# Kernel optimization log

Measured on AMD Instinct MI355X. Metric: run time of the kernel, lower is better.

Reference implementation:

```python
"""Two-layer hybrid causal decoder trunk.

Layer 0 (even): one combined input projection split into (A) a multi-scale causal pooling mixer
(4 channel groups, trailing windows 2/4/8/16, cumulative-sum means minus the token, per-group
linear map, per-channel scale) and (B) stick-breaking attention (8 heads, sigmoid break
probabilities, log-space stick products, strictly causal, swept in 128-query blocks). Outputs are
concatenated into one output projection.
Layer 1 (odd): gated DeltaNet (8 heads, short causal conv on q/k/v, L2-normed q/k, per-head decay,
chunked delta rule, gated RMSNorm output).
Every layer: pre-RMSNorm ConvFFN (gated MLP, causal depthwise conv width 3 between up-projection and
activation), then a per-layer input embedding p[i] projected to D_MODEL, gated by a sigmoid of the
residual stream and added. Final RMSNorm.

Inputs: x (BATCH, SEQ, D_MODEL) float32, p (DEPTH, BATCH, SEQ, 256) float32, plus weights.
Output: (BATCH, SEQ, D_MODEL).
"""
import jax, jax.numpy as jnp
from jax import lax
import numpy as np

D_MODEL = 1024
BATCH = 8
SEQ = 4096
DEPTH = 2

PLE_DIM = 256
MIX_WIDTH = D_MODEL
POOL_WIDTH = MIX_WIDTH // 2
POOL_WINDOWS = (2, 4, 8, 16)
N_POOL_GROUPS = len(POOL_WINDOWS)
POOL_GROUP_DIM = POOL_WIDTH // N_POOL_GROUPS
SB_WIDTH = MIX_WIDTH - POOL_WIDTH
SB_HEAD_DIM = 64
SB_HEADS = SB_WIDTH // SB_HEAD_DIM
SB_BLOCK = 128
GDN_HEAD_DIM = 128
GDN_HEADS = MIX_WIDTH // GDN_HEAD_DIM
GDN_CONV = 4
GDN_CHUNK = 64
FFN_DIM = 2816
FFN_CONV = 3
EPS = 1e-6
N_EVEN = (DEPTH + 1) // 2
N_ODD = DEPTH // 2
EVEN_IN = POOL_WIDTH + 3 * SB_WIDTH
ODD_IN = 4 * MIX_WIDTH + 2 * GDN_HEADS


def rmsnorm(x, gain):
    xf = x.astype(jnp.float32)
    y = xf * lax.rsqrt(jnp.mean(xf * xf, axis=-1, keepdims=True) + EPS)
    return (y * gain.astype(jnp.float32)).astype(x.dtype)


def l2norm(x):
    return x * lax.rsqrt(jnp.sum(x * x, axis=-1, keepdims=True) + EPS)


def causal_dwconv(x, w):
    K = w.shape[0]
    T = x.shape[1]
    xp = jnp.pad(x, ((0, 0), (K - 1, 0), (0, 0)))
    return sum(xp[:, i:i + T] * w[i] for i in range(K))


def pool_mixer(u, pool_w, pool_scale):
    B, T, _ = u.shape
    ug = u.reshape(B, T, N_POOL_GROUPS, POOL_GROUP_DIM).astype(jnp.float32)
    cs = jnp.pad(jnp.cumsum(ug, axis=1), ((0, 0), (1, 0), (0, 0), (0, 0)))
    t = jnp.arange(T)
    win = jnp.array(POOL_WINDOWS, dtype=jnp.int32)
    start = jnp.maximum(t[:, None] + 1 - win[None, :], 0)
    g_idx = jnp.arange(N_POOL_GROUPS)[None, :]
    window_sum = cs[:, 1:] - cs[:, start, g_idx]
    count = (t[:, None] + 1 - start).astype(jnp.float32)
    y = window_sum / count[None, :, :, None] - ug
    y = jnp.einsum('btgc,gcd->btgd', y, pool_w.astype(jnp.float32))
    return (y.reshape(B, T, POOL_WIDTH) * pool_scale.astype(jnp.float32)).astype(u.dtype)


def stick_breaking_attention(q, k, v):
    T = q.shape[2]
    scale = SB_HEAD_DIM ** -0.5
    vf = v.astype(jnp.float32)
    outs = []
    for blk in range(T // SB_BLOCK):
        q0 = blk * SB_BLOCK
        end = q0 + SB_BLOCK
        z = jnp.einsum('bhqd,bhkd->bhqk', q[:, :, q0:end], k[:, :, :end]).astype(jnp.float32) * scale
        q_pos = q0 + jnp.arange(SB_BLOCK)
        k_pos = jnp.arange(end)
        valid = k_pos[None, :] < q_pos[:, None]
        log_1m = jnp.where(valid, jax.nn.log_sigmoid(-z), 0.0)
        log_keep = lax.cumsum(log_1m, axis=3, reverse=True) - log_1m
        a = jnp.where(valid, jnp.exp(jax.nn.log_sigmoid(z) + log_keep), 0.0)
        outs.append(jnp.einsum('bhqk,bhkd->bhqd', a, vf[:, :, :end]))
    return jnp.concatenate(outs, axis=2).astype(v.dtype)


def gated_delta_rule_chunked(q, k, v, g, beta):
    B, H, T, dk = q.shape
    dv = v.shape[-1]
    n = T // GDN_CHUNK
    q = q * dk ** -0.5

    def chunks(a):
        return a.reshape(B, H, n, GDN_CHUNK, *a.shape[3:])

    q, k, v, g, beta = chunks(q), chunks(k), chunks(v), chunks(g), chunks(beta)
    gc = jnp.cumsum(g, axis=-1)
    idx = jnp.arange(GDN_CHUNK)
    incl = idx[:, None] >= idx[None, :]
    strict = idx[:, None] > idx[None, :]
    decay = jnp.where(incl, jnp.exp(jnp.where(incl, gc[..., :, None] - gc[..., None, :], 0.0)), 0.0)
    k_beta = k * beta[..., None]
    a_mat = jnp.where(strict, jnp.einsum('bhncd,bhnsd->bhncs', k_beta, k) * decay, 0.0)
    rhs = jnp.concatenate([v * beta[..., None], k_beta * jnp.exp(gc)[..., None]], axis=-1)
    sol = lax.linalg.triangular_solve(jnp.eye(GDN_CHUNK, dtype=a_mat.dtype) + a_mat, rhs,
                                      left_side=True, lower=True, unit_diagonal=True)
    u, w = sol[..., :dv], sol[..., dv:]
    qk = jnp.einsum('bhncd,bhnsd->bhncs', q, k) * decay
    q_dec = q * jnp.exp(gc)[..., None]
    k_dec = k * jnp.exp(gc[..., -1:] - gc)[..., None]
    g_last = jnp.exp(gc[..., -1])
    xs = (jnp.moveaxis(qk, 2, 0), jnp.moveaxis(u, 2, 0), jnp.moveaxis(w, 2, 0),
          jnp.moveaxis(q_dec, 2, 0), jnp.moveaxis(k_dec, 2, 0), jnp.moveaxis(g_last, 2, 0))

    def step(state, inp):
        qk_c, u_c, w_c, q_c, k_c, gl = inp
        v_new = u_c - jnp.einsum('bhcd,bhde->bhce', w_c, state)
        o = jnp.einsum('bhcd,bhde->bhce', q_c, state) + jnp.einsum('bhcs,bhse->bhce', qk_c, v_new)
        state = state * gl[..., None, None] + jnp.einsum('bhcd,bhce->bhde', k_c, v_new)
        return state, o

    s0 = jnp.zeros((B, H, dk, dv), jnp.float32)
    _, o = lax.scan(step, s0, xs)
    return jnp.moveaxis(o, 0, 2).reshape(B, H, T, dv)


def even_mixer(h, w_in, pool_w, pool_scale, w_out):
    B, T, _ = h.shape
    proj = h @ w_in
    u, q, k, v = jnp.split(proj, [POOL_WIDTH, POOL_WIDTH + SB_WIDTH, POOL_WIDTH + 2 * SB_WIDTH], axis=-1)
    pool_out = pool_mixer(u, pool_w, pool_scale)

    def heads(a):
        return a.reshape(B, T, SB_HEADS, SB_HEAD_DIM).transpose(0, 2, 1, 3)

    attn = stick_breaking_attention(heads(q), heads(k), heads(v))
    attn = attn.transpose(0, 2, 1, 3).reshape(B, T, SB_WIDTH)
    return jnp.concatenate([pool_out, attn], axis=-1) @ w_out


def odd_mixer(h, w_in, conv_w, a_log, dt_bias, norm_w, w_out):
    B, T, _ = h.shape
    proj = h @ w_in
    qkv, z, b, a = jnp.split(proj, [3 * MIX_WIDTH, 4 * MIX_WIDTH, 4 * MIX_WIDTH + GDN_HEADS], axis=-1)
    qkv = jax.nn.silu(causal_dwconv(qkv, conv_w))
    q, k, v = jnp.split(qkv, 3, axis=-1)

    def heads(x_):
        return x_.reshape(B, T, GDN_HEADS, GDN_HEAD_DIM).transpose(0, 2, 1, 3).astype(jnp.float32)

    q, k, v = l2norm(heads(q)), l2norm(heads(k)), heads(v)
    beta = jax.nn.sigmoid(b.astype(jnp.float32)).transpose(0, 2, 1)
    g = (-jnp.exp(a_log.astype(jnp.float32))
         * jax.nn.softplus(a.astype(jnp.float32) + dt_bias.astype(jnp.float32))).transpose(0, 2, 1)
    o = gated_delta_rule_chunked(q, k, v, g, beta).transpose(0, 2, 1, 3)
    o = o * lax.rsqrt(jnp.mean(o * o, axis=-1, keepdims=True) + EPS) * norm_w.astype(jnp.float32)
    o = o * jax.nn.silu(z.reshape(B, T, GDN_HEADS, GDN_HEAD_DIM).astype(jnp.float32))
    return o.reshape(B, T, MIX_WIDTH).astype(h.dtype) @ w_out


def conv_ffn(h, w_up, conv_w, w_down):
    up = causal_dwconv(h @ w_up, conv_w)
    gate, val = jnp.split(up, 2, axis=-1)
    return (jax.nn.silu(gate) * val) @ w_down


def setup_inputs(seed: int = 0) -> dict:
    key = jax.random.key(seed)
    ks = jax.random.split(key, 24)
    f32 = jnp.float32

    def dense(k_, shape, fan_in):
        return jax.random.normal(k_, shape, f32) * fan_in ** -0.5

    def gain(k_, shape):
        return 1.0 + 0.02 * jax.random.normal(k_, shape, f32)

    dt = jnp.exp(jax.random.uniform(ks[11], (N_ODD, GDN_HEADS), f32, np.log(1e-3), np.log(1e-1)))
    return {
        'x': jax.random.normal(ks[0], (BATCH, SEQ, D_MODEL), f32),
        'p': jax.random.normal(ks[1], (DEPTH, BATCH, SEQ, PLE_DIM), f32),
        'mix_norm_e': gain(ks[2], (N_EVEN, D_MODEL)),
        'w_in_e': dense(ks[3], (N_EVEN, D_MODEL, EVEN_IN), D_MODEL),
        'pool_w': dense(ks[4], (N_EVEN, N_POOL_GROUPS, POOL_GROUP_DIM, POOL_GROUP_DIM), POOL_GROUP_DIM),
        'pool_scale': 1.0 + 0.1 * jax.random.normal(ks[5], (N_EVEN, POOL_WIDTH), f32),
        'w_out_e': dense(ks[6], (N_EVEN, MIX_WIDTH, D_MODEL), MIX_WIDTH),
        'mix_norm_o': gain(ks[7], (N_ODD, D_MODEL)),
        'w_in_o': dense(ks[8], (N_ODD, D_MODEL, ODD_IN), D_MODEL),
        'conv_qkv_o': dense(ks[9], (N_ODD, GDN_CONV, 3 * MIX_WIDTH), GDN_CONV),
        'a_log_o': jnp.log(jax.random.uniform(ks[10], (N_ODD, GDN_HEADS), f32, 1.0, 16.0)),
        'dt_bias_o': dt + jnp.log(-jnp.expm1(-dt)),
        'gdn_norm_o': gain(ks[12], (N_ODD, GDN_HEAD_DIM)),
        'w_out_o': dense(ks[13], (N_ODD, MIX_WIDTH, D_MODEL), MIX_WIDTH),
        'ffn_norm': gain(ks[14], (DEPTH, D_MODEL)),
        'w_up': dense(ks[15], (DEPTH, D_MODEL, 2 * FFN_DIM), D_MODEL),
        'ffn_conv': dense(ks[16], (DEPTH, FFN_CONV, 2 * FFN_DIM), FFN_CONV),
        'w_down': dense(ks[17], (DEPTH, FFN_DIM, D_MODEL), FFN_DIM),
        'ple_norm': gain(ks[18], (DEPTH, D_MODEL)),
        'w_ple_gate': dense(ks[19], (DEPTH, D_MODEL, D_MODEL), D_MODEL),
        'w_ple': dense(ks[20], (DEPTH, PLE_DIM, D_MODEL), PLE_DIM),
        'final_norm': gain(ks[21], (D_MODEL,)),
    }


def reference(x, p, mix_norm_e, w_in_e, pool_w, pool_scale, w_out_e,
              mix_norm_o, w_in_o, conv_qkv_o, a_log_o, dt_bias_o, gdn_norm_o, w_out_o,
              ffn_norm, w_up, ffn_conv, w_down, ple_norm, w_ple_gate, w_ple, final_norm):
    for i in range(DEPTH):
        j = i // 2
        if i % 2 == 0:
            x = x + even_mixer(rmsnorm(x, mix_norm_e[j]), w_in_e[j], pool_w[j], pool_scale[j], w_out_e[j])
        else:
            x = x + odd_mixer(rmsnorm(x, mix_norm_o[j]), w_in_o[j], conv_qkv_o[j], a_log_o[j],
                              dt_bias_o[j], gdn_norm_o[j], w_out_o[j])
        x = x + conv_ffn(rmsnorm(x, ffn_norm[i]), w_up[i], ffn_conv[i], w_down[i])
        gate = jax.nn.sigmoid(rmsnorm(x, ple_norm[i]) @ w_ple_gate[i])
        x = x + (p[i] @ w_ple[i]) * gate
    return rmsnorm(x, final_norm)
```

## Files before the change

### kernel.hip

```cpp
#include <hip/hip_runtime.h>
#include <hip/hip_cooperative_groups.h>
#include <stdint.h>
#include <cstdio>
namespace cg = cooperative_groups;

#ifndef REP_PHASE
#define REP_PHASE -1
#endif
#ifndef MULTI_LAUNCH
#define MULTI_LAUNCH 0
#endif

#define DI __device__ __forceinline__
typedef unsigned short bf16_t;
typedef short bf16x8 __attribute__((ext_vector_type(8)));
typedef float f32x4 __attribute__((ext_vector_type(4)));
typedef float f32x2 __attribute__((ext_vector_type(2)));
typedef float f32x16 __attribute__((ext_vector_type(16)));
typedef unsigned u32x4 __attribute__((ext_vector_type(4)));
typedef unsigned u32x2 __attribute__((ext_vector_type(2)));
typedef __bf16 hbf2 __attribute__((ext_vector_type(2)));

DI unsigned pk2(float lo, float hi) { f32x2 v = {lo, hi}; hbf2 r = __builtin_convertvector(v, hbf2); return __builtin_bit_cast(unsigned, r); }
DI bf16_t f2bf(float x) { return (bf16_t)(pk2(x, 0.f) & 0xffffu); }
// ... 358 lines not shown
      const int row = m0 + 64 * wr + 16 * m + fr;
      const float rs = rsqrtf(ssc[row] * (1.f / 1024.f) + EPSF);
#pragma unroll
      for (int q = 0; q < 4; ++q) {
        const int col = n0 + 128 * wc + 32 * q + 8 * fq;
        const f32x4 v0 = acc[m][2 * q] * rs, v1 = acc[m][2 * q + 1] * rs;
        u32x4 o = {pk2(sigmoidf_(v0.x), sigmoidf_(v0.y)), pk2(sigmoidf_(v0.z), sigmoidf_(v0.w)), pk2(sigmoidf_(v1.x), sigmoidf_(v1.y)), pk2(sigmoidf_(v1.z), sigmoidf_(v1.w))};
        *(u32x4*)(gate + (size_t)row * 1024 + col) = o;
      }
    }
  }
}

DI void phase_ple_add(const P& p, int layer, float* ssn, unsigned char* smem, int tid) {
  GEMM_IDS
  bf16_t* xb = (bf16_t*)(p.ws + OFF_XB);
  const bf16_t* wp = (const bf16_t*)(p.ws + OFF_WT_PLE) + (size_t)layer * 1024 * 256;
  const bf16_t* pb = (const bf16_t*)(p.ws + OFF_PB) + (size_t)layer * 32768 * 256;
  const bf16_t* gate = (const bf16_t*)(p.ws + OFF_GATE);
  float* x = p.out;
  for (int i = blockIdx.x; i < 256 * 4; i += gridDim.x) {
    int mt, nt; tile_decode(i, 256, 4, mt, nt);
    const int m0 = mt * 128, n0 = nt * 256;
    const bf16_t* pa = pb + (size_t)(m0 + lrow) * 256;
    f32x4 acc[4][8]; zero_acc8(acc);
    gemm_core(acc, pa, pa + 64 * 256, wp + (size_t)(n0 + permrow(lrow)) * 256, 64 * 256, 8, smem, tid);
    EPI_IDS
#pragma unroll
    for (int m = 0; m < 4; ++m) {
      const int row = m0 + 64 * wr + 16 * m + fr;
      float s = 0.f;
#pragma unroll
      for (int q = 0; q < 4; ++q) {
        const int col = n0 + 128 * wc + 32 * q + 8 * fq;
        const u32x4 gp = *(const u32x4*)(gate + (size_t)row * 1024 + col);
        const f32x4 g0 = {bflo(gp.x), bfhi(gp.x), bflo(gp.y), bfhi(gp.y)}, g1 = {bflo(gp.z), bfhi(gp.z), bflo(gp.w), bfhi(gp.w)};
        const f32x4 v0 = *(const f32x4*)(x + (size_t)row * 1024 + col) + acc[m][2 * q] * g0;
        const f32x4 v1 = *(const f32x4*)(x + (size_t)row * 1024 + col + 4) + acc[m][2 * q + 1] * g1;
        *(f32x4*)(x + (size_t)row * 1024 + col) = v0;
        *(f32x4*)(x + (size_t)row * 1024 + col + 4) = v1;
        u32x4 o = {pk2(v0.x, v0.y), pk2(v0.z, v0.w), pk2(v1.x, v1.y), pk2(v1.z, v1.w)};
        *(u32x4*)(xb + (size_t)row * 1024 + col) = o;
        s += v0.x * v0.x + v0.y * v0.y + v0.z * v0.z + v0.w * v0.w + v1.x * v1.x + v1.y * v1.y + v1.z * v1.z + v1.w * v1.w;
      }
      s += __shfl_xor(s, 16); s += __shfl_xor(s, 32);
      if (fq == 0) atomicAdd(ssn + row, s);
      __builtin_amdgcn_sched_barrier(0);
    }
  }
}

DI void phase_in_o(const P& p, int qi, unsigned char* smem, int tid) {
  GEMM_IDS
  const bf16_t* xb = (const bf16_t*)(p.ws + OFF_XB); const bf16_t* wt = (const bf16_t*)(p.ws + OFF_WT_INO);
  const float* ssc = (const float*)(p.ws + OFF_SS) + 3 * NTOK;
  bf16_t* qkv = (bf16_t*)(p.ws + OFF_QKV); float* gb = (float*)(p.ws + OFF_GB);
  const float* a_log = p.in[10]; const float* dt_bias = p.in[11];
  for (int i = blockIdx.x; i < 64 * 13; i += gridDim.x) {
    int mt, nt; tile_decode(i, 64, 13, mt, nt);
    const int mq0 = mt * 128, m0 = qi * 8192 + mq0, n0 = nt * 256;
    const bf16_t* pa = xb + (size_t)(m0 + lrow) * 1024;
    f32x4 acc[4][8]; zero_acc8(acc);
    gemm_core(acc, pa, pa + 64 * 1024, wt + (size_t)(n0 + permrow(lrow)) * 1024, 64 * 1024, 32, smem, tid);
    EPI_IDS
#pragma unroll
    for (int m = 0; m < 4; ++m) {
      const int rl = 64 * wr + 16 * m + fr;
      const float rs = rsqrtf(ssc[m0 + rl] * (1.f / 1024.f) + EPSF);
      if (nt < 12) {
#pragma unroll
        for (int q = 0; q < 4; ++q) {
          const int col = n0 + 128 * wc + 32 * q + 8 * fq;
          const f32x4 v0 = acc[m][2 * q] * rs, v1 = acc[m][2 * q + 1] * rs;
          u32x4 o = {pk2(v0.x, v0.y), pk2(v0.z, v0.w), pk2(v1.x, v1.y), pk2(v1.z, v1.w)};
          *(u32x4*)(qkv + (size_t)(mq0 + rl) * 3072 + col) = o;
        }
      } else if (wc == 0 && fq < 2) {
        const f32x4 v0 = acc[m][0] * rs, v1 = acc[m][1] * rs;
        float o[8];
#pragma unroll
        for (int j = 0; j < 8; ++j) {
          const float vv = j < 4 ? v0[j] : v1[j - 4];
          if (fq == 0) o[j] = sigmoidf_(vv);
          else {
            const float xx = vv + dt_bias[j];
            const float sp = fmaxf(xx, 0.f) + log1pf(__expf(-fabsf(xx)));
            o[j] = -__expf(a_log[j]) * sp;
          }
        }
        float* gp = gb + (size_t)(m0 + rl) * 16 + 8 * fq;
        *(f32x4*)gp = (f32x4){o[0], o[1], o[2], o[3]}; *(f32x4*)(gp + 4) = (f32x4){o[4], o[5], o[6], o[7]};
      }
    }
  }
}

DI void phase_z_gate(const P& p, unsigned char* smem, int tid) {
  GEMM_IDS
  const bf16_t* xb = (const bf16_t*)(p.ws + OFF_XB); const bf16_t* wt = (const bf16_t*)(p.ws + OFF_WT_Z);
  const float* ssc = (const float*)(p.ws + OFF_SS) + 3 * NTOK;
  const bf16_t* ob_in = (const bf16_t*)(p.ws + OFF_UT);
  bf16_t* ob = (bf16_t*)(p.ws + OFF_OB);
  const float* nw = p.in[12];
  for (int i = blockIdx.x; i < 256 * 4; i += gridDim.x) {
    int mt, nt; tile_decode(i, 256, 4, mt, nt);
    const int m0 = mt * 128, n0 = nt * 256;
    const bf16_t* pa = xb + (size_t)(m0 + lrow) * 1024;
    f32x4 acc[4][8]; zero_acc8(acc);
    gemm_core(acc, pa, pa + 64 * 1024, wt + (size_t)(n0 + permrow(lrow)) * 1024, 64 * 1024, 32, smem, tid);
    EPI_IDS
    const int hd = 2 * nt + wc;
#pragma unroll
    for (int m = 0; m < 4; ++m) {
      const int row = m0 + 64 * wr + 16 * m + fr;
      const int chunk = ((row >> 12) * 8 + hd) * 64 + ((row & 4095) >> 6);
      const bf16_t* op = ob_in + (size_t)chunk * 8192 + (row & 63) * 64 + 8 * fq;
      u32x4 ov[4];
      float s = 0.f;
#pragma unroll
      for (int q = 0; q < 4; ++q) {
        ov[q] = *(const u32x4*)(op + (q >> 1) * 4096 + 32 * (q & 1));
        const float a0 = bflo(ov[q].x), a1 = bfhi(ov[q].x), a2 = bflo(ov[q].y), a3 = bfhi(ov[q].y), a4 = bflo(ov[q].z), a5 = bfhi(ov[q].z), a6 = bflo(ov[q].w), a7 = bfhi(ov[q].w);
        s += a0 * a0 + a1 * a1 + a2 * a2 + a3 * a3 + a4 * a4 + a5 * a5 + a6 * a6 + a7 * a7;
      }
      s += __shfl_xor(s, 16); s += __shfl_xor(s, 32);
      const float on = rsqrtf(s * (1.f / 128.f) + EPSF);
      const float rs = rsqrtf(ssc[row] * (1.f / 1024.f) + EPSF);
#pragma unroll
      for (int q = 0; q < 4; ++q) {
        const int cl = 32 * q + 8 * fq;
        const f32x4 z0 = acc[m][2 * q] * rs, z1 = acc[m][2 * q + 1] * rs;
        const f32x4 w0 = *(const f32x4*)(nw + cl), w1 = *(const f32x4*)(nw + cl + 4);
        const f32x4 o0 = {bflo(ov[q].x), bfhi(ov[q].x), bflo(ov[q].y), bfhi(ov[q].y)}, o1 = {bflo(ov[q].z), bfhi(ov[q].z), bflo(ov[q].w), bfhi(ov[q].w)};
        float r[8];
#pragma unroll
        for (int j = 0; j < 4; ++j) { r[j] = o0[j] * on * w0[j] * siluf_(z0[j]); r[4 + j] = o1[j] * on * w1[j] * siluf_(z1[j]); }
        u32x4 o = {pk2(r[0], r[1]), pk2(r[2], r[3]), pk2(r[4], r[5]), pk2(r[6], r[7])};
        *(u32x4*)(ob + (size_t)row * 1024 + n0 + 128 * wc + cl) = o;
      }
      __builtin_amdgcn_sched_barrier(0);
    }
  }
}

#ifndef DUMMY_MODE
#define DUMMY_MODE -1
#endif
DI void phase_dummy(const P& p, int mode, unsigned char* smem, int tid) {
  GEMM_IDS
  const bf16_t* xb = (const bf16_t*)(p.ws + OFF_XB);
  const bf16_t* wg = (const bf16_t*)(p.ws + OFF_WT_PLEG);
  for (int i = blockIdx.x; i < 256 * 4; i += gridDim.x) {
    int mt, nt; tile_decode(i, 256, 4, mt, nt);
    if (mode == 1) { mt = 0; nt = 0; }
    if (mode == 2) { mt = blockIdx.x & 255; nt = 0; }
    const int m0 = mt * 128, n0 = nt * 256;
    const bf16_t* pa = xb + (size_t)(m0 + lrow) * 1024;
    f32x4 acc[4][8]; zero_acc8(acc);
    gemm_core(acc, pa, pa + 64 * 1024, wg + (size_t)(n0 + lrow) * 1024, 64 * 1024, 32, smem, tid);
    EPI_IDS
    float s = 0.f;
#pragma unroll
    for (int m = 0; m < 4; ++m)
#pragma unroll
      for (int n = 0; n < 8; ++n) s += acc[m][n].x + acc[m][n].y + acc[m][n].z + acc[m][n].w;
    if (s == 123456.789f) ((float*)(p.ws + OFF_GL))[0] = s;
  }
}

DI void attn_item(const P& p, int item, unsigned char* smem, int tid) {
  const int lane = tid & 63, w = tid >> 6, r = lane & 31, hh = lane >> 5;
  const int bh = item & 63, jj = item >> 6;
  int qb; { const int a = jj & 7, grp = jj >> 3; qb = grp == 0 ? 31 - a : grp == 1 ? 16 + a : grp == 2 ? 15 - a : a; }
  const int b = bh >> 3, h = bh & 7;
  const int q0 = qb * 128, qw = q0 + 32 * w;
  const bf16_t* proj = (const bf16_t*)(p.ws + OFF_PROJ0);
  const bf16_t* vT = (const bf16_t*)(p.ws + OFF_VT) + (size_t)bh * 64 * 4096;
  bf16x8 qf[4];
  {
    const bf16_t* qp = proj + (size_t)(b * 4096 + qw + r) * 1536 + 512 + h * 64 + 8 * hh;
#pragma unroll
    for (int s = 0; s < 4; ++s) qf[s] = *(const bf16x8*)(qp + 16 * s);
  }
  f32x16 oacc[2];
#pragma unroll
  for (int i = 0; i < 16; ++i) { oacc[0][i] = 0.f; oacc[1][i] = 0.f; }
  float carry = 0.f;
  const int ntile = q0 / 64 + 2;
  const int lrow = tid >> 3, lc = tid & 7;
  const bf16_t* kbase = proj + (size_t)(b * 4096 + lrow) * 1536 + 1024 + h * 64 + 8 * lc;
  const bf16_t* vbase = vT + (size_t)lrow * 4096 + 8 * lc;
  unsigned char* sK = smem;
  unsigned char* sV = smem + 16384;
  const int kst = lrow * 128 + ((lc ^ (lrow & 7)) << 4);
  const int vst = lrow * 136 + lc * 16;
  u32x4 rk[2], rv[2];
  int kt = ntile - 1;
#pragma unroll
  for (int i = 0; i < 2; ++i) { rk[i] = *(const u32x4*)(kbase + (size_t)(kt * 64 + 32 * i) * 1536); rv[i] = *(const u32x4*)(vbase + (size_t)(32 * i) * 4096 + kt * 64); }
  __syncthreads();
#pragma unroll
  for (int i = 0; i < 2; ++i) {
    *(u32x4*)(sK + kst + i * 4096) = rk[i];
    *(u32x2*)(sV + vst + i * 4352) = (u32x2){rv[i].x, rv[i].y}; *(u32x2*)(sV + vst + i * 4352 + 8) = (u32x2){rv[i].z, rv[i].w};
  }
  __syncthreads();
  int cur = 0;
  for (; kt >= 0; --kt) {
    if (kt > 0) {
#pragma unroll
      for (int i = 0; i < 2; ++i) { rk[i] = *(const u32x4*)(kbase + (size_t)((kt - 1) * 64 + 32 * i) * 1536); rv[i] = *(const u32x4*)(vbase + (size_t)(32 * i) * 4096 + (kt - 1) * 64); }
    }
    const unsigned char* cK = sK + cur * 8192; const unsigned char* cV = sV + cur * 8704;
    const int s0 = kt * 64;
#pragma unroll
    for (int sub = 1; sub >= 0; --sub) {
      const int ks = s0 + 32 * sub;
      if (ks <= qw) {
        f32x16 sc;
#pragma unroll
        for (int i = 0; i < 16; ++i) sc[i] = 0.f;
#pragma unroll
        for (int s = 0; s < 4; ++s) {
          const bf16x8 kf = *(const bf16x8*)(cK + (32 * sub + r) * 128 + (((2 * s + hh) ^ (r & 7)) << 4));
          sc = mfma32(kf, qf[s], sc);
        }
        float sp[16], ls[16];
#pragma unroll
        for (int i = 0; i < 16; ++i) {
          const float z = sc[i];
          sp[i] = flog2(1.f + fexp2(z));
          ls[i] = z - sp[i];
        }
        if (ks == qw) {
#pragma unroll
          for (int i = 0; i < 16; ++i) { const bool valid = crow(i, hh) < r; sp[i] = valid ? sp[i] : 0.f; ls[i] = valid ? ls[i] : -1e30f; }
        }
        float G[4], Pp[4], Tt[4];
#pragma unroll
        for (int g = 0; g < 4; ++g) { G[g] = (sp[4 * g] + sp[4 * g + 1]) + (sp[4 * g + 2] + sp[4 * g + 3]); Pp[g] = __shfl_xor(G[g], 32); Tt[g] = G[g] + Pp[g]; }
        float after = carry;
        f32x16 av;
#pragma unroll
        for (int g = 3; g >= 0; --g) {
          float base = after + (hh == 0 ? Pp[g] : 0.f);
          float k3 = base, k2 = k3 + sp[4 * g + 3], k1 = k2 + sp[4 * g + 2], k0 = k1 + sp[4 * g + 1];
          av[4 * g + 3] = fexp2(ls[4 * g + 3] - k3); av[4 * g + 2] = fexp2(ls[4 * g + 2] - k2);
          av[4 * g + 1] = fexp2(ls[4 * g + 1] - k1); av[4 * g + 0] = fexp2(ls[4 * g + 0] - k0);
          after += Tt[g];
        }
        carry = after;
#pragma unroll
        for (int s = 0; s < 2; ++s) {
          const bf16x8 ap = pack_step(av, s);
#pragma unroll
          for (int dt = 0; dt < 2; ++dt) {
            const unsigned char* vp = cV + (32 * dt + r) * 136 + (32 * sub + 16 * s + 4 * hh) * 2;
            const bf16x8 vf = mk8(*(const u32x2*)vp, *(const u32x2*)(vp + 16));
            oacc[dt] = mfma32(vf, ap, oacc[dt]);
          }
        }
      }
    }
    if (kt > 0) {
      unsigned char* nK = sK + (cur ^ 1) * 8192; unsigned char* nV = sV + (cur ^ 1) * 8704;
#pragma unroll
      for (int i = 0; i < 2; ++i) {
        *(u32x4*)(nK + kst + i * 4096) = rk[i];
        *(u32x2*)(nV + vst + i * 4352) = (u32x2){rv[i].x, rv[i].y}; *(u32x2*)(nV + vst + i * 4352 + 8) = (u32x2){rv[i].z, rv[i].w};
      }
    }
    int* flg = (int*)(smem + 34816) + 4 * cur;
    { const bool wdone = (__ballot(carry < 160.f) == 0ull); if (lane == 0) flg[w] = wdone ? 1 : 0; }
    __syncthreads();
    if (flg[0] + flg[1] + flg[2] + flg[3] == 4) break;
    cur ^= 1;
  }
  bf16_t* cat = (bf16_t*)(p.ws + OFF_CAT) + (size_t)(b * 4096 + qw + r) * 1024 + 512 + h * 64;
#pragma unroll
  for (int dt = 0; dt < 2; ++dt)
#pragma unroll
    for (int g = 0; g < 4; ++g) {
      u32x2 o = {pk2(oacc[dt][4 * g], oacc[dt][4 * g + 1]), pk2(oacc[dt][4 * g + 2], oacc[dt][4 * g + 3])};
      *(u32x2*)(cat + 32 * dt + 8 * g + 4 * hh) = o;
    }
}

DI void pool_item(const P& p, int item, unsigned char* smem, int tid) {
  const int lane = tid & 63, wid = tid >> 6, wr = wid >> 1, wc = wid & 1, fr = lane & 15, fq = lane >> 4; const int lrow = tid >> 3, lc = tid & 7; (void)lane;
  const int g = item & 3, mt = item >> 2;
  const int m0 = mt * 128;
  const bf16_t* proj = (const bf16_t*)(p.ws + OFF_PROJ0);
  const bf16_t* wt = (const bf16_t*)(p.ws + OFF_WT_POOL) + (size_t)g * 128 * 128;
  unsigned char* sA = smem; unsigned char* sB = smem + 32768;
  __syncthreads();
  {
    const int st_off = lrow * 128 + ((lc ^ (lrow & 7)) << 4);
#pragma unroll
    for (int kt = 0; kt < 2; ++kt)
#pragma unroll
      for (int i = 0; i < 4; ++i) *(u32x4*)(sB + kt * 16384 + st_off + i * 4096) = *(const u32x4*)(wt + (size_t)(lrow + 32 * i) * 128 + kt * 64 + 8 * lc);
  }
  {
    const int c = tid & 127, half = tid >> 7;
    const int w = 2 << g;
    const int tb = (m0 & 4095) + 64 * half;
    const bf16_t* up = proj + (size_t)(m0 - (m0 & 4095)) * 1536 + g * 128 + c;
    float run = 0.f;
    for (int k = 1; k < w; ++k) { const int t = tb - k; if (t >= 0) run += bf2f(up[(size_t)t * 1536]); }
    const int stg = c >> 6, kk = c & 63, chk = kk >> 3, wi = kk & 7;
    for (int rr = 0; rr < 64; ++rr) {
      const int t = tb + rr; const int lr = 64 * half + rr;
      const float ut = bf2f(up[(size_t)t * 1536]);
      run += ut;
      const int cnt = (t + 1 < w) ? (t + 1) : w;
      const float y = run / (float)cnt - ut;
      *(bf16_t*)(sA + stg * 16384 + lr * 128 + ((chk ^ (lr & 7)) << 4) + wi * 2) = f2bf(y);
      if (t - w + 1 >= 0) run -= bf2f(up[(size_t)(t - w + 1) * 1536]);
    }
  }
  __syncthreads();
  f32x4 acc[4][4]; zero_acc(acc);
  const int a_rd = (64 * wr + fr) * 128, b_rd = (64 * wc + fr) * 128;
  const int sw0 = (fq ^ (fr & 7)) << 4, sw1 = ((4 + fq) ^ (fr & 7)) << 4;
  mma_stage(acc, sA, sB, a_rd, b_rd, sw0, sw1);
  mma_stage(acc, sA + 16384, sB + 16384, a_rd, b_rd, sw0, sw1);
  const float* psc = p.in[5] + g * 128;
  bf16_t* cat = (bf16_t*)(p.ws + OFF_CAT);
#pragma unroll
  for (int m = 0; m < 4; ++m) {
    const int row = m0 + 64 * wr + 16 * m + fr;
#pragma unroll
    for (int n = 0; n < 4; ++n) {
      const int cl = 64 * wc + 16 * n + 4 * fq;
      const f32x4 s4 = *(const f32x4*)(psc + cl);
      const f32x4 v = acc[m][n] * s4;
      u32x2 o = {pk2(v.x, v.y), pk2(v.z, v.w)};
      *(u32x2*)(cat + (size_t)row * 1024 + g * 128 + cl) = o;
    }
  }
}


template <int I> struct SolveRow {
  static DI void run(float (&sol)[64], const float* A_v) {
    float s = sol[I];
#pragma unroll
    for (int g8 = 0; g8 < (I + 31) / 32; ++g8) {
      f32x4 a[8];
#pragma unroll
      for (int q = 0; q < 8; ++q) if (32 * g8 + 4 * q < I) a[q] = *(const f32x4*)(A_v + I * 68 + 32 * g8 + 4 * q);
#pragma unroll
      for (int q = 0; q < 8; ++q) {
        const int j = 32 * g8 + 4 * q;
        if (j + 0 < I) s -= a[q].x * sol[j + 0];
        if (j + 1 < I) s -= a[q].y * sol[j + 1];
        if (j + 2 < I) s -= a[q].z * sol[j + 2];
        if (j + 3 < I) s -= a[q].w * sol[j + 3];
      }
      __builtin_amdgcn_sched_barrier(0);
    }
    sol[I] = s;
    SolveRow<I + 1>::run(sol, A_v);
  }
};
template <> struct SolveRow<64> { static DI void run(float (&)[64], const float*) {} };

constexpr int GD_RAW = 0, GD_Q = 18224, GD_K = GD_Q + 17408, GD_V = GD_K + 17408, GD_GC = GD_V + 17408, GD_BETA = GD_GC + 256, GD_CW = GD_BETA + 256;
DI void gdn_chunk_item(const P& p, int qi, int item, unsigned char* smem, int tid) {
  const int lane = tid & 63, w = tid >> 6, r = lane & 31, hh = lane >> 5;
  const int h = item & 7, n = (item >> 3) & 63, bq = item >> 9;
  const int b = 2 * qi + bq;
  const int chunk = (b * 8 + h) * 64 + n;
  const bf16_t* qkv = (const bf16_t*)(p.ws + OFF_QKV) + (size_t)(bq * 4096) * 3072;
  const float* gb = (const float*)(p.ws + OFF_GB);
  const float* cw = p.in[9];
  float* gc_s = (float*)(smem + GD_GC); float* beta_s = (float*)(smem + GD_BETA);
  __syncthreads();
  if (w == 0) {
    const int tok = b * 4096 + 64 * n + lane;
    float g = gb[(size_t)tok * 16 + 8 + h]; const float be = gb[(size_t)tok * 16 + h];
#pragma unroll
    for (int off = 1; off < 64; off <<= 1) { const float t = __shfl_up(g, off); if (lane >= off) g += t; }
    gc_s[lane] = g; beta_s[lane] = be;
  }
#pragma unroll 1
  for (int pp = 0; pp < 3; ++pp) {
    for (int i = 0; i < 5; ++i) {
      const int idx = tid + 256 * i;
      if (idx < 1072) {
        const int rr = idx >> 4, c = idx & 15; const int t = 64 * n - 3 + rr;
        u32x4 v = {0u, 0u, 0u, 0u};
        if (t >= 0) v = *(const u32x4*)(qkv + (size_t)t * 3072 + pp * 1024 + h * 128 + 8 * c);
        *(u32x4*)(smem + GD_RAW + rr * 272 + 16 * c) = v;
      }
    }
#pragma unroll
    for (int i = 0; i < 2; ++i) { const int idx = tid + 256 * i; ((float*)(smem + GD_CW))[idx] = cw[(size_t)(idx >> 7) * 3072 + pp * 1024 + h * 128 + (idx & 127)]; }
    __syncthreads();
    {
      const int row = tid >> 2, qtr = tid & 3; const int ch0 = 32 * qtr;
      float y[32];
#pragma unroll
      for (int sub = 0; sub < 4; ++sub) {
        float a[8];
#pragma unroll
        for (int e = 0; e < 8; ++e) a[e] = 0.f;
#pragma unroll
        for (int tap = 0; tap < 4; ++tap) {
          const u32x4 xv = *(const u32x4*)(smem + GD_RAW + (row + tap) * 272 + (ch0 + 8 * sub) * 2);
          const float* wp = (const float*)(smem + GD_CW) + tap * 128 + ch0 + 8 * sub;
          const f32x4 w0 = *(const f32x4*)wp, w1 = *(const f32x4*)(wp + 4);
          a[0] += w0.x * bflo(xv.x); a[1] += w0.y * bfhi(xv.x); a[2] += w0.z * bflo(xv.y); a[3] += w0.w * bfhi(xv.y);
          a[4] += w1.x * bflo(xv.z); a[5] += w1.y * bfhi(xv.z); a[6] += w1.z * bflo(xv.w); a[7] += w1.w * bfhi(xv.w);
        }
#pragma unroll
        for (int e = 0; e < 8; ++e) y[8 * sub + e] = siluf_(a[e]);
        __builtin_amdgcn_sched_barrier(0);
      }
      if (pp < 2) {
        float s = 0.f;
#pragma unroll
        for (int e = 0; e < 32; ++e) s += y[e] * y[e];
        s += __shfl_xor(s, 1); s += __shfl_xor(s, 2);
        const float inv = rsqrtf(s + EPSF) * (pp == 0 ? 0.08838834764831845f : 1.f);
#pragma unroll
        for (int e = 0; e < 32; ++e) y[e] *= inv;
      }
      unsigned char* dst = smem + (pp == 0 ? GD_Q : pp == 1 ? GD_K : GD_V) + row * 272 + ch0 * 2;
#pragma unroll
      for (int sub = 0; sub < 4; ++sub) {
        u32x4 o = {pk2(y[8 * sub], y[8 * sub + 1]), pk2(y[8 * sub + 2], y[8 * sub + 3]), pk2(y[8 * sub + 4], y[8 * sub + 5]), pk2(y[8 * sub + 6], y[8 * sub + 7])};
        *(u32x4*)(dst + 16 * sub) = o;
      }
    }
    __syncthreads();
  }
  float* A_s = (float*)(smem + GD_RAW);
  bf16_t* qkb = (bf16_t*)(p.ws + OFF_QK) + (size_t)chunk * 4096;
  {
    const int ti = w >> 1, tj = w & 1;
    const int j = 32 * tj + r;
    if (ti == 0 && tj == 1) {
#pragma unroll
      for (int reg = 0; reg < 16; ++reg) qkb[(32 * ti + crow(reg, hh)) * 64 + j] = 0;
    } else {
      f32x16 kk, qk;
#pragma unroll
      for (int i = 0; i < 16; ++i) { kk[i] = 0.f; qk[i] = 0.f; }
#pragma unroll
      for (int s = 0; s < 8; ++s) {
        const bf16x8 bfrag = *(const bf16x8*)(smem + GD_K + (32 * tj + r) * 272 + (16 * s + 8 * hh) * 2);
        const bf16x8 akf = *(const bf16x8*)(smem + GD_K + (32 * ti + r) * 272 + (16 * s + 8 * hh) * 2);
        const bf16x8 aqf = *(const bf16x8*)(smem + GD_Q + (32 * ti + r) * 272 + (16 * s + 8 * hh) * 2);
        kk = mfma32(akf, bfrag, kk); qk = mfma32(aqf, bfrag, qk);
      }
      const float gcj = gc_s[j];
#pragma unroll
      for (int reg = 0; reg < 16; ++reg) {
        const int i = 32 * ti + crow(reg, hh);
        const float dec = (i >= j) ? __expf(gc_s[i] - gcj) : 0.f;
        A_s[i * 68 + j] = (i > j) ? beta_s[i] * kk[reg] * dec : 0.f;
        qkb[i * 64 + j] = f2bf((i >= j) ? qk[reg] * dec : 0.f);
      }
    }
  }
  __syncthreads();
  {
    const int col = tid; const bool isw = col >= 128; const int d = col & 127;
    int vz; asm volatile("v_mov_b32 %0, 0" : "=v"(vz));
    const float* A_v = A_s + vz; const float* gc_v = gc_s + vz; const float* beta_v = beta_s + vz;
    const unsigned char* src = smem + (isw ? GD_K : GD_V) + d * 2;
    float sol[64];
#pragma unroll
    for (int i = 0; i < 64; ++i) {
      float v = bf2f(*(const bf16_t*)(src + i * 272)) * beta_v[i];
      if (isw) v *= __expf(gc_v[i]);
      sol[i] = v;
    }
    SolveRow<1>::run(sol, A_v);
    __syncthreads();
    if (!isw) {
      bf16_t* ut = (bf16_t*)(p.ws + OFF_UT) + (size_t)chunk * 8192 + d * 64;
#pragma unroll
      for (int c8 = 0; c8 < 8; ++c8) {
        u32x4 o = {pk2(sol[8 * c8], sol[8 * c8 + 1]), pk2(sol[8 * c8 + 2], sol[8 * c8 + 3]), pk2(sol[8 * c8 + 4], sol[8 * c8 + 5]), pk2(sol[8 * c8 + 6], sol[8 * c8 + 7])};
        *(u32x4*)(ut + 8 * c8) = o;
      }
      unsigned char* qp = smem + GD_Q + d * 2;
#pragma unroll
      for (int i = 0; i < 64; ++i) { const float v = bf2f(*(const bf16_t*)(qp + i * 272)) * __expf(gc_v[i]); *(bf16_t*)(qp + i * 272) = f2bf(v); }
    } else {
      unsigned char* wp = smem + GD_V + d * 2;
#pragma unroll
      for (int i = 0; i < 64; ++i) *(bf16_t*)(wp + i * 272) = f2bf(-sol[i]);
      bf16_t* kd = (bf16_t*)(p.ws + OFF_KD) + (size_t)chunk * 8192 + d * 64;
      const float gl = gc_v[63];
#pragma unroll
      for (int c8 = 0; c8 < 8; ++c8) {
        float kv[8];
#pragma unroll
        for (int e = 0; e < 8; ++e) kv[e] = bf2f(*(const bf16_t*)(smem + GD_K + (8 * c8 + e) * 272 + d * 2)) * __expf(gl - gc_v[8 * c8 + e]);
        u32x4 o = {pk2(kv[0], kv[1]), pk2(kv[2], kv[3]), pk2(kv[4], kv[5]), pk2(kv[6], kv[7])};
        *(u32x4*)(kd + 8 * c8) = o;
      }
    }
    if (tid == 0) ((float*)(p.ws + OFF_GL))[chunk] = __expf(gc_s[63]);
    __syncthreads();
    {
      bf16_t* wn = (bf16_t*)(p.ws + OFF_WN) + (size_t)chunk * 8192;
      bf16_t* qd = (bf16_t*)(p.ws + OFF_QD) + (size_t)chunk * 8192;
#pragma unroll 1
      for (int i = 0; i < 4; ++i) {
        const int idx = tid + 256 * i; const int lo = (idx >> 4) * 272 + (idx & 15) * 16;
        *(u32x4*)(wn + (size_t)idx * 8) = *(const u32x4*)(smem + GD_V + lo);
        *(u32x4*)(qd + (size_t)idx * 8) = *(const u32x4*)(smem + GD_Q + lo);
      }
    }
  }
}

constexpr int SC_W = 0, SC_QD = 17408, SC_QK = 34816, SC_KD = 34816 + 9216, SC_U = 34816 + 9216 + 18432;
DI bf16x8 pack44(const f32x4& a, const f32x4& b) { u32x4 v = {pk2(a.x, a.y), pk2(a.z, a.w), pk2(b.x, b.y), pk2(b.z, b.w)}; return __builtin_bit_cast(bf16x8, v); }
DI void scan_item(const P& p, int item, unsigned char* smem, int tid) {
  const int lane = tid & 63, w = tid >> 6, fr = lane & 15, fq = lane >> 4;
  const int bh = item >> 1, hf = item & 1;
  const bf16_t* WN = (const bf16_t*)(p.ws + OFF_WN); const bf16_t* QD = (const bf16_t*)(p.ws + OFF_QD);
  const bf16_t* KD = (const bf16_t*)(p.ws + OFF_KD); const bf16_t* QK = (const bf16_t*)(p.ws + OFF_QK);
  bf16_t* UT = (bf16_t*)(p.ws + OFF_UT) + hf * 4096; const float* GL = (const float*)(p.ws + OFF_GL);
  f32x4 S[8];
#pragma unroll
  for (int dt = 0; dt < 8; ++dt) S[dt] = (f32x4){0.f, 0.f, 0.f, 0.f};
  u32x4 st[16];
  const int chunk0 = bh * 64;
#define SC_LOAD(CH) do { \
    const size_t cb = (size_t)(CH) * 8192; \
    _Pragma("unroll") for (int i = 0; i < 4; ++i) { st[i] = *(const u32x4*)(WN + cb + (size_t)(tid + 256 * i) * 8); st[4 + i] = *(const u32x4*)(QD + cb + (size_t)(tid + 256 * i) * 8); st[10 + i] = *(const u32x4*)(KD + cb + (size_t)(tid + 256 * i) * 8); } \
    _Pragma("unroll") for (int i = 0; i < 2; ++i) { st[8 + i] = *(const u32x4*)(QK + (size_t)(CH) * 4096 + (size_t)(tid + 256 * i) * 8); st[14 + i] = *(const u32x4*)(UT + cb + (size_t)(tid + 256 * i) * 8); } \
  } while (0)
#define SC_STORE() do { \
    _Pragma("unroll") for (int i = 0; i < 4; ++i) { const int idx = tid + 256 * i; const int o16 = (idx >> 4) * 272 + (idx & 15) * 16; *(u32x4*)(smem + SC_W + o16) = st[i]; *(u32x4*)(smem + SC_QD + o16) = st[4 + i]; \
      const int o8 = (idx >> 3) * 144 + (idx & 7) * 16; *(u32x4*)(smem + SC_KD + o8) = st[10 + i]; } \
    _Pragma("unroll") for (int i = 0; i < 2; ++i) { const int idx = tid + 256 * i; const int o8 = (idx >> 3) * 144 + (idx & 7) * 16; *(u32x4*)(smem + SC_QK + o8) = st[8 + i]; *(u32x4*)(smem + SC_U + o8) = st[14 + i]; } \
  } while (0)
  SC_LOAD(chunk0);
  __syncthreads();
  for (int n = 0; n < 64; ++n) {
    const int chunk = chunk0 + n;
    SC_STORE();
    __syncthreads();
    if (n + 1 < 64) SC_LOAD(chunk + 1);
    f32x4 vn[4];
#pragma unroll
    for (int ct = 0; ct < 4; ++ct) { const u32x2 u = *(const u32x2*)(smem + SC_U + (16 * w + fr) * 144 + (16 * ct + 4 * fq) * 2); vn[ct] = (f32x4){bflo(u.x), bfhi(u.x), bflo(u.y), bfhi(u.y)}; }
    const float gl = GL[chunk];
    bf16x8 Sp[4];
#pragma unroll
    for (int kk = 0; kk < 4; ++kk) Sp[kk] = pack44(S[2 * kk], S[2 * kk + 1]);
#pragma unroll
    for (int ct = 0; ct < 4; ++ct)
#pragma unroll
      for (int kk = 0; kk < 4; ++kk) {
        const unsigned char* ap = smem + SC_W + (16 * ct + fr) * 272 + (32 * kk + 4 * fq) * 2;
        vn[ct] = mfma16(mk8(*(const u32x2*)ap, *(const u32x2*)(ap + 32)), Sp[kk], vn[ct]);
      }
    bf16x8 vp[2];
    vp[0] = pack44(vn[0], vn[1]); vp[1] = pack44(vn[2], vn[3]);
#pragma unroll
    for (int ct = 0; ct < 4; ++ct) {
      f32x4 o = {0.f, 0.f, 0.f, 0.f};
#pragma unroll
      for (int kk = 0; kk < 4; ++kk) {
        const unsigned char* ap = smem + SC_QD + (16 * ct + fr) * 272 + (32 * kk + 4 * fq) * 2;
        o = mfma16(mk8(*(const u32x2*)ap, *(const u32x2*)(ap + 32)), Sp[kk], o);
      }
#pragma unroll
      for (int kc = 0; kc < 2; ++kc) {
        const unsigned char* ap = smem + SC_QK + (16 * ct + fr) * 144 + (32 * kc + 4 * fq) * 2;
        o = mfma16(mk8(*(const u32x2*)ap, *(const u32x2*)(ap + 32)), vp[kc], o);
      }
      bf16_t* op = UT + (size_t)chunk * 8192 + (size_t)(16 * ct + 4 * fq) * 64 + 16 * w + fr;
      op[0] = f2bf(o.x); op[64] = f2bf(o.y); op[128] = f2bf(o.z); op[192] = f2bf(o.w);
    }
#pragma unroll
    for (int dt = 0; dt < 8; ++dt) {
      S[dt] = S[dt] * gl;
#pragma unroll
      for (int kc = 0; kc < 2; ++kc) {
        const unsigned char* ap = smem + SC_KD + (16 * dt + fr) * 144 + (32 * kc + 4 * fq) * 2;
        S[dt] = mfma16(mk8(*(const u32x2*)ap, *(const u32x2*)(ap + 32)), vp[kc], S[dt]);
      }
    }
    __syncthreads();
  }
}

DI void phase_final(const P& p, int tid) {
  const int lane = tid & 63, wid = tid >> 6;
  float* x = p.out; const float* g = p.in[21];
  for (int row = blockIdx.x * 4 + wid; row < NTOK; row += gridDim.x * 4) {
    f32x4 v[4]; float s = 0.f;
#pragma unroll
    for (int i = 0; i < 4; ++i) { v[i] = *(const f32x4*)(x + (size_t)row * 1024 + 256 * i + 4 * lane); s += v[i].x * v[i].x + v[i].y * v[i].y + v[i].z * v[i].z + v[i].w * v[i].w; }
#pragma unroll
    for (int off = 32; off > 0; off >>= 1) s += __shfl_xor(s, off);
    const float rs = rsqrtf(s * (1.f / 1024.f) + EPSF);
#pragma unroll
    for (int i = 0; i < 4; ++i) { const f32x4 gg = *(const f32x4*)(g + 256 * i + 4 * lane); *(f32x4*)(x + (size_t)row * 1024 + 256 * i + 4 * lane) = v[i] * rs * gg; }
  }
}


#define XB_TMO      128
#define XB_XCNT(j)  (256  + 64 * (j))
#define XB_XSUB(j)  (1280 + 64 * (j))
#define XB_XGEN(j)  (2304 + 64 * (j))
#define XB_TOP      3328
#define XB_TOPGEN   3392
#define XCD_BAR_WORDS 3456
#define XB_SPIN_CAP (1u << 18)
#define LAS __attribute__((address_space(3)))
DI unsigned xb_ld(unsigned* p)              { return __hip_atomic_load(p, __ATOMIC_RELAXED, __HIP_MEMORY_SCOPE_AGENT); }
DI unsigned xb_add(unsigned* p, unsigned v) { return __hip_atomic_fetch_add(p, v, __ATOMIC_RELAXED, __HIP_MEMORY_SCOPE_AGENT); }
DI unsigned xb_xcc_id() { return (unsigned)__builtin_amdgcn_s_getreg((3 << 11) | 20) & 0xFu; }
#define XB_SPIN(cond, bar) do { unsigned _sp = 0; while (cond) { __builtin_amdgcn_s_sleep(1); \
    if ((++_sp & 255u) == 0u) { if (xb_ld(&(bar)[XB_TMO])) break; if (_sp > XB_SPIN_CAP) { atomicAdd(&(bar)[XB_TMO], 1u); break; } } } } while (0)
struct XcdBarrier { unsigned* bar; unsigned x; volatile LAS unsigned* st; };
DI XcdBarrier xcd_barrier_post(unsigned* bar, volatile LAS unsigned* st) {
  XcdBarrier b; b.bar = bar; b.x = xb_xcc_id(); b.st = st;
  if (threadIdx.x == 0) (void)xb_add(&bar[XB_XCNT(b.x)], 1u);
  return b;
}
DI void xcd_barrier_complete(unsigned* bar, unsigned x, unsigned& nloc, unsigned& nx) {
  const unsigned G = gridDim.x * gridDim.y * gridDim.z;
  unsigned sum, cnt, mine, sp = 0u;
  for (;;) {
    sum = 0u; cnt = 0u; mine = 0u;
#pragma unroll
    for (unsigned j = 0; j < 16; ++j) { const unsigned c = xb_ld(&bar[XB_XCNT(j)]); sum += c; cnt += (c > 0u) ? 1u : 0u; mine = (j == x) ? c : mine; }
    if (sum == G) break;
    __builtin_amdgcn_s_sleep(1);
    if ((++sp & 255u) == 0u) { if (xb_ld(&bar[XB_TMO])) break; if (sp > XB_SPIN_CAP) { atomicAdd(&bar[XB_TMO], 1u); break; } }
  }
  nloc = mine > 0u ? mine : 1u; nx = cnt > 0u ? cnt : 1u;
}
DI void xcd_barrier(const XcdBarrier& b) {
  asm volatile("s_waitcnt vmcnt(0)" ::: "memory");
  __syncthreads();
  if (threadIdx.x == 0) {
    unsigned* bar = b.bar;
    unsigned bx = b.x;
    asm volatile("" : "+s"(bar), "+s"(bx));
    __builtin_amdgcn_s_waitcnt(0);
    unsigned nloc = b.st[0], nx = b.st[1];
    if (nloc == 0u) { xcd_barrier_complete(bar, bx, nloc, nx); b.st[0] = nloc; b.st[1] = nx; }
    const unsigned old = xb_add(&bar[XB_XSUB(bx)], 1u);
    const unsigned gen = old / nloc;
    if (old + 1u == (gen + 1u) * nloc) {
      __builtin_amdgcn_fence(__ATOMIC_RELEASE, "agent");
      asm volatile("s_waitcnt vmcnt(0)" ::: "memory");
      const unsigned og = xb_add(&bar[XB_TOP], 1u);
      const unsigned tg = og / nx;
      if (og + 1u == (tg + 1u) * nx) xb_add(&bar[XB_TOPGEN], 1u);
      else XB_SPIN(xb_ld(&bar[XB_TOPGEN]) == tg, bar);
      __builtin_amdgcn_fence(__ATOMIC_ACQUIRE, "agent");
      xb_add(&bar[XB_XGEN(bx)], 1u);
      asm volatile("s_waitcnt vmcnt(0)" ::: "memory");
    } else {
      XB_SPIN(xb_ld(&bar[XB_XGEN(bx)]) == gen, bar);
      __builtin_amdgcn_fence(__ATOMIC_ACQUIRE, "agent");
      asm volatile("s_waitcnt vmcnt(0)" ::: "memory");
    }
  }
  __syncthreads();
}

constexpr int N_PHASES = 24;
typedef const __attribute__((address_space(4))) P* KP;
DI P loadP(KP kp) {
  P p;
#pragma unroll
  for (int i = 0; i < 22; ++i) p.in[i] = kp->in[i];
  p.out = kp->out; p.ws = kp->ws;
  return p;
}
#define SSP(k) ((float*)(p.ws + OFF_SS) + (k) * NTOK)
#define PH_BEGIN { KP kp = (KP)__builtin_amdgcn_kernarg_segment_ptr(); asm volatile("" : "+s"(kp)); \
    unsigned zz_; asm volatile("v_mov_b32 %0, 0" : "=v"(zz_)); \
    int tid = wbase + (int)__builtin_amdgcn_mbcnt_hi(~0u, __builtin_amdgcn_mbcnt_lo(~0u, zz_)); asm volatile("" : "+v"(tid)); \
    const P p = loadP(kp);
#define PH_END } xcd_barrier(xb);

__global__ void __launch_bounds__(256, 2) mega(P p_arg, int ph_lo, int ph_hi) {
  extern __shared__ __attribute__((aligned(16))) unsigned char smem[];
  __shared__ uint4 xb_words;
  cg::grid_group grid = cg::this_grid();
  if (threadIdx.x == 0) xb_words = make_uint4(0u, 0u, 0u, 0u);
  __syncthreads();
  const int wbase = __builtin_amdgcn_readfirstlane((int)(threadIdx.x & ~63u));
  XcdBarrier xb = xcd_barrier_post((unsigned*)(p_arg.ws + OFF_BAR), (volatile LAS unsigned*)&xb_words);
  if (ph_hi < 0) grid.sync();

// ... 76 lines not shown
```

Before: 4.148 ms.

## Vectorize pooling window sums and prefetch next GDN conv inputs into registers

The pooling staging loop is rewritten so each thread loads 16-byte vectors covering 8 channels across a 23-token register window. Each output's trailing-window sum is recomputed directly instead of running a serial scalar cumulative scan with strided 2-byte loads, and results are written as packed 16-byte stores. Separately, the GDN chunk item prefetches the raw q/k/v rows and conv weights for the next projection into registers while the current one is computed, overlapping global load latency with the conv work. This costs more registers, which may reduce occupancy, and some redundant adds in the pooling window sum.

```diff
diff --git a/kernel.hip b/kernel.hip
--- a/kernel.hip
+++ b/kernel.hip
@@ -684,21 +684,40 @@
       for (int i = 0; i < 4; ++i) *(u32x4*)(sB + kt * 16384 + st_off + i * 4096) = *(const u32x4*)(wt + (size_t)(lrow + 32 * i) * 128 + kt * 64 + 8 * lc);
   }
   {
-    const int c = tid & 127, half = tid >> 7;
+    const int c8 = tid & 15, rg = tid >> 4;
+    const int r0 = 8 * rg;
     const int w = 2 << g;
-    const int tb = (m0 & 4095) + 64 * half;
-    const bf16_t* up = proj + (size_t)(m0 - (m0 & 4095)) * 1536 + g * 128 + c;
-    float run = 0.f;
-    for (int k = 1; k < w; ++k) { const int t = tb - k; if (t >= 0) run += bf2f(up[(size_t)t * 1536]); }
-    const int stg = c >> 6, kk = c & 63, chk = kk >> 3, wi = kk & 7;
-    for (int rr = 0; rr < 64; ++rr) {
-      const int t = tb + rr; const int lr = 64 * half + rr;
-      const float ut = bf2f(up[(size_t)t * 1536]);
-      run += ut;
-      const int cnt = (t + 1 < w) ? (t + 1) : w;
-      const float y = run / (float)cnt - ut;
-      *(bf16_t*)(sA + stg * 16384 + lr * 128 + ((chk ^ (lr & 7)) << 4) + wi * 2) = f2bf(y);
-      if (t - w + 1 >= 0) run -= bf2f(up[(size_t)(t - w + 1) * 1536]);
+    const int tb = (m0 & 4095) + r0;
+    const bf16_t* up = proj + (size_t)(m0 - (m0 & 4095)) * 1536 + g * 128 + 8 * c8;
+    u32x4 v[23];
+#pragma unroll
+    for (int j = 0; j < 23; ++j) {
+      const int t = tb - 15 + j;
+      v[j] = (u32x4){0u, 0u, 0u, 0u};
+      if (t >= 0 && j >= 16 - w) v[j] = *(const u32x4*)(up + (size_t)t * 1536);
+    }
+    float md[16];
+#pragma unroll
+    for (int d = 0; d < 16; ++d) md[d] = (d >= 16 - w) ? 1.f : 0.f;
+#pragma unroll
+    for (int i = 0; i < 8; ++i) {
+      float s[8];
+#pragma unroll
+      for (int e = 0; e < 8; ++e) s[e] = 0.f;
+#pragma unroll
+      for (int d = 0; d < 16; ++d) {
+        const u32x4 x = v[i + d]; const float m = md[d];
+        s[0] += m * bflo(x.x); s[1] += m * bfhi(x.x); s[2] += m * bflo(x.y); s[3] += m * bfhi(x.y);
+        s[4] += m * bflo(x.z); s[5] += m * bfhi(x.z); s[6] += m * bflo(x.w); s[7] += m * bfhi(x.w);
+      }
+      const int t = tb + i; const int cnt = (t + 1 < w) ? (t + 1) : w;
+      const float inv = 1.f / (float)cnt;
+      const u32x4 xc = v[15 + i];
+      const float y0 = s[0] * inv - bflo(xc.x), y1 = s[1] * inv - bfhi(xc.x), y2 = s[2] * inv - bflo(xc.y), y3 = s[3] * inv - bfhi(xc.y);
+      const float y4 = s[4] * inv - bflo(xc.z), y5 = s[5] * inv - bfhi(xc.z), y6 = s[6] * inv - bflo(xc.w), y7 = s[7] * inv - bfhi(xc.w);
+      const int lr = r0 + i;
+      u32x4 o = {pk2(y0, y1), pk2(y2, y3), pk2(y4, y5), pk2(y6, y7)};
+      *(u32x4*)(sA + (c8 >> 3) * 16384 + lr * 128 + (((c8 & 7) ^ (lr & 7)) << 4)) = o;
     }
   }
   __syncthreads();
@@ -759,6 +778,13 @@
   const float* cw = p.in[9];
   float* gc_s = (float*)(smem + GD_GC); float* beta_s = (float*)(smem + GD_BETA);
   __syncthreads();
+  u32x4 rawr[5]; float cwr[2];
+#define GD_LOADP(PP) do { \
+    _Pragma("unroll") for (int i = 0; i < 5; ++i) { const int idx = tid + 256 * i; const int rr_ = idx >> 4, c_ = idx & 15; const int t_ = 64 * n - 3 + rr_; \
+      rawr[i] = (u32x4){0u, 0u, 0u, 0u}; if (idx < 1072 && t_ >= 0) rawr[i] = *(const u32x4*)(qkv + (size_t)t_ * 3072 + (PP) * 1024 + h * 128 + 8 * c_); } \
+    _Pragma("unroll") for (int i = 0; i < 2; ++i) { const int idx = tid + 256 * i; cwr[i] = cw[(size_t)(idx >> 7) * 3072 + (PP) * 1024 + h * 128 + (idx & 127)]; } \
+  } while (0)
+  GD_LOADP(0);
   if (w == 0) {
     const int tok = b * 4096 + 64 * n + lane;
     float g = gb[(size_t)tok * 16 + 8 + h]; const float be = gb[(size_t)tok * 16 + h];
@@ -768,18 +794,12 @@
   }
 #pragma unroll 1
   for (int pp = 0; pp < 3; ++pp) {
-    for (int i = 0; i < 5; ++i) {
-      const int idx = tid + 256 * i;
-      if (idx < 1072) {
-        const int rr = idx >> 4, c = idx & 15; const int t = 64 * n - 3 + rr;
-        u32x4 v = {0u, 0u, 0u, 0u};
-        if (t >= 0) v = *(const u32x4*)(qkv + (size_t)t * 3072 + pp * 1024 + h * 128 + 8 * c);
-        *(u32x4*)(smem + GD_RAW + rr * 272 + 16 * c) = v;
-      }
-    }
-#pragma unroll
-    for (int i = 0; i < 2; ++i) { const int idx = tid + 256 * i; ((float*)(smem + GD_CW))[idx] = cw[(size_t)(idx >> 7) * 3072 + pp * 1024 + h * 128 + (idx & 127)]; }
+#pragma unroll
+    for (int i = 0; i < 5; ++i) { const int idx = tid + 256 * i; if (idx < 1072) *(u32x4*)(smem + GD_RAW + (idx >> 4) * 272 + 16 * (idx & 15)) = rawr[i]; }
+#pragma unroll
+    for (int i = 0; i < 2; ++i) ((float*)(smem + GD_CW))[tid + 256 * i] = cwr[i];
     __syncthreads();
+    if (pp < 2) GD_LOADP(pp + 1);
     {
       const int row = tid >> 2, qtr = tid & 3; const int ch0 = 32 * qtr;
       float y[32];
```

Result: no change. 4.123 ms (-0.6%).
